# Kernel tuning notes

Hardware: AMD Instinct MI355X
Metric: run time of the kernel (lower is better)

The kernel has to match this reference:

```python
import math
import jax, jax.numpy as jnp
from jax import lax

D_MODEL = 1024
BATCH = 8
SEQ = 2048
DEPTH = 4
DEC_BATCH = 128
DEC_SEQ = 4
PAST_LEN = 8192

MIX_WIDTH = D_MODEL
GDN_HEADS = 4
GDN_HEAD_DIM = (MIX_WIDTH // 2) // GDN_HEADS
GDN_KEY = GDN_HEADS * GDN_HEAD_DIM
GDN_VAL = GDN_HEADS * GDN_HEAD_DIM
CONV_WIDTH = 4
CONV_CH = 2 * GDN_KEY + GDN_VAL
GDN_CHUNK = 64
SWA_HEADS = 8
SWA_KV_HEADS = 2
SWA_WIDTH = MIX_WIDTH - GDN_VAL
SWA_HEAD_DIM = SWA_WIDTH // SWA_HEADS
SWA_GROUP = SWA_HEADS // SWA_KV_HEADS
SWA_KV_WIDTH = SWA_KV_HEADS * SWA_HEAD_DIM
WINDOW = 128
D_FF = 2816
EPS = 1e-6
L2_EPS = 1e-6
OFF_Z = CONV_CH
OFF_B = OFF_Z + GDN_VAL
OFF_A = OFF_B + GDN_HEADS
OFF_SQ = OFF_A + GDN_HEADS
OFF_SK = OFF_SQ + SWA_WIDTH
OFF_SV = OFF_SK + SWA_KV_WIDTH
IN_COLS = OFF_SV + SWA_KV_WIDTH


def _rmsnorm(x, w):
    xf = x.astype(jnp.float32)
    y = xf * lax.rsqrt(jnp.mean(xf * xf, axis=-1, keepdims=True) + EPS)
    return (y * w.astype(jnp.float32)).astype(x.dtype)


def _swiglu(x, w_gate, w_up, w_down):
    return (jax.nn.silu(x @ w_gate) * (x @ w_up)) @ w_down


def _l2norm(x):
    return x * lax.rsqrt(jnp.sum(x * x, axis=-1, keepdims=True) + L2_EPS)


def _short_conv(u, buf, w):
    L = u.shape[1]
    full = jnp.concatenate([buf.astype(u.dtype), u], axis=1)
    out = sum(full[:, i:i + L] * w[i] for i in range(CONV_WIDTH))
    return jax.nn.silu(out), full[:, -(CONV_WIDTH - 1):]


def _gated_delta_chunked(q, k, v, g, beta, s0):
    B, L, H, DK = q.shape
    DV = v.shape[-1]
    C = min(GDN_CHUNK, L)
    pad = (-L) % C
    if pad:
        pw = ((0, 0), (0, pad), (0, 0), (0, 0))
        q, k, v = jnp.pad(q, pw), jnp.pad(k, pw), jnp.pad(v, pw)
        g, beta = jnp.pad(g, pw[:3]), jnp.pad(beta, pw[:3])
    N = (L + pad) // C

    def blk(t):
        return jnp.moveaxis(t.reshape((B, N, C, H) + t.shape[3:]), 3, 1)

    q, k, v, g, beta = blk(q), blk(k), blk(v), blk(g), blk(beta)
    gc = jnp.cumsum(g, axis=-1)
    idx = jnp.arange(C)
    causal = idx[:, None] >= idx[None, :]
    strict = idx[:, None] > idx[None, :]
    decay = jnp.exp(jnp.where(causal, gc[..., :, None] - gc[..., None, :], -jnp.inf))
    kb = k * beta[..., None]
    a_mat = jnp.where(strict, jnp.einsum('bhnid,bhnjd->bhnij', kb, k) * decay, 0.0)
    lhs = a_mat + jnp.eye(C, dtype=jnp.float32)
    rhs = jnp.concatenate([v * beta[..., None], kb * jnp.exp(gc)[..., None]], axis=-1)
    sol = lax.linalg.triangular_solve(lhs, rhs, left_side=True, lower=True, unit_diagonal=True)
    w_val, k_cum = sol[..., :DV], sol[..., DV:]
    qk = jnp.einsum('bhnid,bhnjd->bhnij', q, k) * decay
    q_dec = q * jnp.exp(gc)[..., None]
    k_dec = k * jnp.exp(gc[..., -1:] - gc)[..., None]
    c_dec = jnp.exp(gc[..., -1])
    xs = tuple(jnp.moveaxis(t, 2, 0) for t in (w_val, k_cum, qk, q_dec, k_dec, c_dec))

    def step(S, inp):
        w_i, kc_i, qk_i, qd_i, kd_i, cd_i = inp
        u = w_i - jnp.einsum('bhck,bhkv->bhcv', kc_i, S)
        o = jnp.einsum('bhck,bhkv->bhcv', qd_i, S) + jnp.einsum('bhij,bhjv->bhiv', qk_i, u)
        S = S * cd_i[..., None, None] + jnp.einsum('bhck,bhcv->bhkv', kd_i, u)
        return S, o

    s_final, o = lax.scan(step, s0, xs)
    o = jnp.moveaxis(jnp.moveaxis(o, 0, 2), 1, 3).reshape(B, N * C, H, DV)[:, :L]
    return o, s_final


def _gdn_branch(h_qkv, z, b, a, conv_buf, s0, conv_w, a_log, dt_bias, norm_w):
    B, L, _ = h_qkv.shape
    u, new_buf = _short_conv(h_qkv, conv_buf, conv_w)
    u = u.astype(jnp.float32)
    q = _l2norm(u[..., :GDN_KEY].reshape(B, L, GDN_HEADS, GDN_HEAD_DIM)) * (GDN_HEAD_DIM ** -0.5)
    k = _l2norm(u[..., GDN_KEY:2 * GDN_KEY].reshape(B, L, GDN_HEADS, GDN_HEAD_DIM))
    v = u[..., 2 * GDN_KEY:].reshape(B, L, GDN_HEADS, GDN_HEAD_DIM)
    beta = jax.nn.sigmoid(b.astype(jnp.float32))
    g = -jnp.exp(a_log.astype(jnp.float32)) * jax.nn.softplus(a.astype(jnp.float32) + dt_bias.astype(jnp.float32))
    o, s_new = _gated_delta_chunked(q, k, v, g, beta, s0.astype(jnp.float32))
    o = o * lax.rsqrt(jnp.mean(o * o, axis=-1, keepdims=True) + EPS) * norm_w.astype(jnp.float32)
    o = o * jax.nn.silu(z.astype(jnp.float32).reshape(B, L, GDN_HEADS, GDN_HEAD_DIM))
    return o.reshape(B, L, GDN_VAL).astype(h_qkv.dtype), new_buf, s_new


def _sink_attention(q, k, v, allowed, sinks):
    s = jnp.einsum('bnqhgd,bnkhd->bnhgqk', q, k).astype(jnp.float32) * (SWA_HEAD_DIM ** -0.5)
    s = jnp.where(allowed[None, :, None, None], s, -jnp.inf)
    sink = jnp.broadcast_to(sinks.astype(jnp.float32)[None, None, :, :, None, None], s.shape[:-1] + (1,))
    p = jax.nn.softmax(jnp.concatenate([s, sink], axis=-1), axis=-1)[..., :-1]
    return jnp.einsum('bnhgqk,bnkhd->bnqhgd', p.astype(v.dtype), v)


def _swa_branch(q, k, v, k_buf, v_buf, sinks, norm_w):
    B, L = q.shape[:2]
    q = q.reshape(B, L, SWA_KV_HEADS, SWA_GROUP, SWA_HEAD_DIM)
    k = k.reshape(B, L, SWA_KV_HEADS, SWA_HEAD_DIM)
    v = v.reshape(B, L, SWA_KV_HEADS, SWA_HEAD_DIM)
    sk = sinks.reshape(SWA_KV_HEADS, SWA_GROUP)
    if k_buf is None:
        N = L // WINDOW
        qb = q.reshape(B, N, WINDOW, SWA_KV_HEADS, SWA_GROUP, SWA_HEAD_DIM)

        def band(t):
            prev = jnp.concatenate([jnp.zeros_like(t[:, :WINDOW]), t[:, :L - WINDOW]], axis=1)
            shp = (B, N, WINDOW, SWA_KV_HEADS, SWA_HEAD_DIM)
            return jnp.concatenate([prev.reshape(shp), t.reshape(shp)], axis=2)

        i = jnp.arange(WINDOW)[:, None]
        j = jnp.arange(2 * WINDOW)[None, :]
        diff = i + WINDOW - j
        local = (diff >= 0) & (diff < WINDOW)
        allowed = local[None] & ((jnp.arange(N) > 0)[:, None, None] | (j >= WINDOW)[None])
        o = _sink_attention(qb, band(k), band(v), allowed, sk).reshape(B, L, SWA_WIDTH)
        buf_len = min(WINDOW, L)
        k_new, v_new = k[:, -buf_len:], v[:, -buf_len:]
    else:
        buf_len = k_buf.shape[1]
        kk = jnp.concatenate([k_buf.astype(k.dtype), k], axis=1)
        vv = jnp.concatenate([v_buf.astype(v.dtype), v], axis=1)
        i = jnp.arange(L)[:, None]
        j = jnp.arange(buf_len + L)[None, :]
        diff = buf_len + i - j
        allowed = ((diff >= 0) & (diff < WINDOW))[None]
        o = _sink_attention(q[:, None], kk[:, None], vv[:, None], allowed, sk).reshape(B, L, SWA_WIDTH)
        k_new, v_new = kk[:, -buf_len:], vv[:, -buf_len:]
    return _rmsnorm(o, norm_w), k_new, v_new


def _layer(x, conv_buf, gdn_s, k_buf, v_buf, p):
    (n1, g1, u1, d1, nm, w_in, conv_w, a_log, dt_bias, gdn_norm, sinks, swa_norm, w_out, n2, g2, u2, d2) = p
    x = x + 0.5 * _swiglu(_rmsnorm(x, n1), g1, u1, d1)
    h = _rmsnorm(x, nm) @ w_in
    gdn_o, conv_new, s_new = _gdn_branch(h[..., :OFF_Z], h[..., OFF_Z:OFF_B], h[..., OFF_B:OFF_A],
                                         h[..., OFF_A:OFF_SQ], conv_buf, gdn_s, conv_w, a_log, dt_bias, gdn_norm)
    swa_o, k_new, v_new = _swa_branch(h[..., OFF_SQ:OFF_SK], h[..., OFF_SK:OFF_SV], h[..., OFF_SV:],
                                      k_buf, v_buf, sinks, swa_norm)
    x = x + jnp.concatenate([gdn_o, swa_o], axis=-1) @ w_out
    x = x + 0.5 * _swiglu(_rmsnorm(x, n2), g2, u2, d2)
    return x, conv_new, s_new, k_new, v_new


def setup_inputs(seed: int = 0) -> dict:
    key = jax.random.key(seed)
    ks = jax.random.split(key, 32)
    f32 = jnp.float32
    nrm = lambda k, shp, s: jax.random.normal(k, shp, f32) * s
    gain = lambda k, shp: 1.0 + 0.02 * jax.random.normal(k, shp, f32)
    buf_len = min(WINDOW, PAST_LEN)
    a_init = jax.random.uniform(ks[10], (DEPTH, GDN_HEADS), f32, 1.0, 16.0)
    dt = jnp.exp(jax.random.uniform(ks[11], (DEPTH, GDN_HEADS), f32) * (math.log(0.1) - math.log(0.001)) + math.log(0.001))
    return {
        "x_prompt": nrm(ks[0], (BATCH, SEQ, D_MODEL), 1.0),
        "x_sample": nrm(ks[1], (DEC_BATCH, DEC_SEQ, D_MODEL), 1.0),
        "state_gdn_conv": nrm(ks[2], (DEPTH, DEC_BATCH, CONV_WIDTH - 1, CONV_CH), 1.0),
        "state_gdn": nrm(ks[3], (DEPTH, DEC_BATCH, GDN_HEADS, GDN_HEAD_DIM, GDN_HEAD_DIM), GDN_HEAD_DIM ** -0.5),
        "cache_swa_k": nrm(ks[4], (DEPTH, DEC_BATCH, buf_len, SWA_KV_HEADS, SWA_HEAD_DIM), 1.0),
        "cache_swa_v": nrm(ks[5], (DEPTH, DEC_BATCH, buf_len, SWA_KV_HEADS, SWA_HEAD_DIM), 1.0),
        "ffn1_norm": gain(ks[6], (DEPTH, D_MODEL)),
        "ffn1_w_gate": nrm(ks[7], (DEPTH, D_MODEL, D_FF), D_MODEL ** -0.5),
        "ffn1_w_up": nrm(ks[8], (DEPTH, D_MODEL, D_FF), D_MODEL ** -0.5),
        "ffn1_w_down": nrm(ks[9], (DEPTH, D_FF, D_MODEL), D_FF ** -0.5),
        "mix_norm": gain(ks[12], (DEPTH, D_MODEL)),
        "w_in": nrm(ks[13], (DEPTH, D_MODEL, IN_COLS), D_MODEL ** -0.5),
        "gdn_conv_w": nrm(ks[14], (DEPTH, CONV_WIDTH, CONV_CH), CONV_WIDTH ** -0.5),
        "gdn_a_log": jnp.log(a_init),
        "gdn_dt_bias": dt + jnp.log(-jnp.expm1(-dt)),
        "gdn_out_norm": gain(ks[15], (DEPTH, GDN_HEAD_DIM)),
        "swa_sinks": nrm(ks[16], (DEPTH, SWA_HEADS), 0.5),
        "swa_out_norm": gain(ks[17], (DEPTH, SWA_WIDTH)),
        "w_out": nrm(ks[18], (DEPTH, MIX_WIDTH, D_MODEL), MIX_WIDTH ** -0.5),
        "ffn2_norm": gain(ks[19], (DEPTH, D_MODEL)),
        "ffn2_w_gate": nrm(ks[20], (DEPTH, D_MODEL, D_FF), D_MODEL ** -0.5),
        "ffn2_w_up": nrm(ks[21], (DEPTH, D_MODEL, D_FF), D_MODEL ** -0.5),
        "ffn2_w_down": nrm(ks[22], (DEPTH, D_FF, D_MODEL), D_FF ** -0.5),
        "final_norm": gain(ks[23], (D_MODEL,)),
    }


def reference(x_prompt, x_sample, state_gdn_conv, state_gdn, cache_swa_k, cache_swa_v,
              ffn1_norm, ffn1_w_gate, ffn1_w_up, ffn1_w_down, mix_norm, w_in, gdn_conv_w,
              gdn_a_log, gdn_dt_bias, gdn_out_norm, swa_sinks, swa_out_norm, w_out,
              ffn2_norm, ffn2_w_gate, ffn2_w_up, ffn2_w_down, final_norm):
    xp, xs = x_prompt, x_sample
    bp = xp.shape[0]
    pc, ps, pk, pv = [], [], [], []
    sc, ss, sk, sv = [], [], [], []
    for l in range(DEPTH):
        p = (ffn1_norm[l], ffn1_w_gate[l], ffn1_w_up[l], ffn1_w_down[l], mix_norm[l], w_in[l],
             gdn_conv_w[l], gdn_a_log[l], gdn_dt_bias[l], gdn_out_norm[l], swa_sinks[l],
             swa_out_norm[l], w_out[l], ffn2_norm[l], ffn2_w_gate[l], ffn2_w_up[l], ffn2_w_down[l])
# ... rest of the reference not shown
```

## Files before the change

kernel.hip:

```cpp
#include <hip/hip_runtime.h>
#include <hip/hip_cooperative_groups.h>
#include <cstdio>
namespace cg = cooperative_groups;

#define LAS __attribute__((address_space(3)))
typedef unsigned short bf16_t;
typedef short bf16x8 __attribute__((ext_vector_type(8)));
typedef float f32x4 __attribute__((ext_vector_type(4)));
typedef float f32x2 __attribute__((ext_vector_type(2)));
typedef unsigned u32x4 __attribute__((ext_vector_type(4)));
typedef unsigned u32x2 __attribute__((ext_vector_type(2)));

constexpr int TP = 16384, TSM = 512, TT = TP + TSM, DM = 1024, FF = 2816, HC = 2816, INC = 2824;
constexpr int C_Z = 1536, C_SQ = 2048, C_SK = 2560, C_SV = 2688;
constexpr int NTHR = 512, LDS_MAIN = 131072, LDS_BYTES = LDS_MAIN + 16;
constexpr size_t E_GU = (size_t)2 * FF * DM, E_DN = (size_t)DM * FF, E_IN = (size_t)HC * DM, E_OUT = (size_t)DM * DM;
constexpr size_t O_GU1 = 0, O_DN1 = O_GU1 + E_GU, O_IN = O_DN1 + E_DN, O_OUT = O_IN + E_IN, O_GU2 = O_OUT + E_OUT, O_DN2 = O_GU2 + E_GU, WL_ELEMS = O_DN2 + E_DN;
constexpr size_t WS_W = 0;
constexpr size_t WS_X = WS_W + 4 * WL_ELEMS * 2;
constexpr size_t WS_XN = WS_X + (size_t)TT * DM * 4;
constexpr size_t WS_H = WS_XN + (size_t)TT * DM * 2;
constexpr size_t WS_O = WS_H + (size_t)TT * HC * 2;
constexpr size_t WS_G = WS_O + (size_t)TT * DM * 4;
constexpr size_t G_ITEM = 8192 * 4 + 4096;
// ... 532 lines not shown
            __builtin_amdgcn_sched_barrier(0);
#pragma unroll
            for (int c = 0; c < 16; ++c) cur[c] = nxt[c];
        }
        bf16_t* dst = tid < 128 ? wg + tid : kcg + (tid - 128);
#pragma unroll
        for (int k = 0; k < 32; ++k) { const unsigned w2 = pk2(ap[k].x, ap[k].y); dst[(2 * k) * 128] = (bf16_t)(w2 & 0xffffu); dst[(2 * k + 1) * 128] = (bf16_t)(w2 >> 16); }
    }
    __syncthreads();
}

__device__ __forceinline__ void gdn_sample(PP p, int l, int it, LAS unsigned char* lds) {
    const int tid = get_tid(), lane = tid & 63, wave = tid >> 6;
    const int hh = it & 3, b = it >> 2;
    const bf16_t* hb = (const bf16_t*)(p->ws + WS_H);
    const float* ba = (const float*)(p->ws + WS_BA);
    float* oraw = (float*)(p->ws + WS_O);
    LAS float* val = (LAS float*)lds;
    LAS float* valn = val + 4 * 384;
    LAS float* red = valn + 4 * 256;
    LAS float* kqs = red + 4 * 2 * 512;
    const int trow = TP + b * 4;
    const int dv = tid & 127, kq = tid >> 7;
    const size_t sbase = ((size_t)(l * 128 + b) * 4 + hh) * 16384 + (size_t)(32 * kq) * 128 + dv;
    if (tid < 384) {
        const int part = tid >> 7, d = tid & 127, col = part * 512 + hh * 128 + d;
        float full[7];
#pragma unroll
        for (int r = 0; r < 3; ++r) full[r] = p->in[2][((size_t)(l * 128 + b) * 3 + r) * 1536 + col];
#pragma unroll
        for (int i = 0; i < 4; ++i) full[3 + i] = bf2f(hb[(size_t)(trow + i) * HC + col]);
        float cw[4];
#pragma unroll
        for (int i = 0; i < 4; ++i) cw[i] = p->in[12][((size_t)l * 4 + i) * 1536 + col];
#pragma unroll
        for (int t = 0; t < 4; ++t) val[t * 384 + tid] = silu_f(cw[0] * full[t] + cw[1] * full[t + 1] + cw[2] * full[t + 2] + cw[3] * full[t + 3]);
#pragma unroll
        for (int r = 0; r < 3; ++r) p->out[OUT_CONV_S + ((size_t)(l * 128 + b) * 3 + r) * 1536 + col] = full[4 + r];
    }
    __syncthreads();
    {
        const int t = wave & 3, part = wave >> 2;
        const float q0 = val[t * 384 + lane], q1 = val[t * 384 + 64 + lane], k0 = val[t * 384 + 128 + lane], k1 = val[t * 384 + 192 + lane];
        const float scq = rsqrtf(wave_sum(q0 * q0 + q1 * q1) + 1e-6f) * 0.08838834764831845f, sck = rsqrtf(wave_sum(k0 * k0 + k1 * k1) + 1e-6f);
        const float dqk = wave_sum(q0 * k0 + q1 * k1);
        if (part == 0) { valn[t * 256 + lane] = q0 * scq; valn[t * 256 + 64 + lane] = q1 * scq; if (lane == 0) kqs[t] = dqk * scq * sck; }
        else { valn[t * 256 + 128 + lane] = k0 * sck; valn[t * 256 + 192 + lane] = k1 * sck; }
    }
    float dec[4], beta[4];
    {
        const float alog = -expf(p->in[13][l * 4 + hh]), dtb = p->in[14][l * 4 + hh];
#pragma unroll
        for (int t = 0; t < 4; ++t) {
            const float av = ba[(size_t)(trow + t) * 8 + 4 + hh] + dtb, bv = ba[(size_t)(trow + t) * 8 + hh];
            const float sp = av > 20.f ? av : log1pf(expf(av));
            dec[t] = expf(alog * sp); beta[t] = 1.f / (1.f + expf(-bv));
        }
    }
    __syncthreads();
    float S[32];
#pragma unroll
    for (int i = 0; i < 32; ++i) S[i] = p->in[3][sbase + (size_t)i * 128];
#pragma unroll
    for (int t = 0; t < 4; ++t) {
        const LAS float* qv = valn + t * 256 + 32 * kq; const LAS float* kv = qv + 128;
        float pk = 0.f, pq = 0.f;
#pragma unroll
        for (int i = 0; i < 32; ++i) { S[i] *= dec[t]; pk += S[i] * kv[i]; pq += S[i] * qv[i]; }
        LAS float* r0 = red + (t * 2 + 0) * 512; LAS float* r1 = red + (t * 2 + 1) * 512;
        r0[kq * 128 + dv] = pk; r1[kq * 128 + dv] = pq;
        __syncthreads();
        const float sk = (r0[dv] + r0[128 + dv]) + (r0[256 + dv] + r0[384 + dv]);
        const float u = beta[t] * (val[t * 384 + 256 + dv] - sk);
#pragma unroll
        for (int i = 0; i < 32; ++i) S[i] += kv[i] * u;
        if (kq == 0) oraw[(size_t)(trow + t) * DM + hh * 128 + dv] = ((r1[dv] + r1[128 + dv]) + (r1[256 + dv] + r1[384 + dv])) + u * kqs[t];
    }
    float* so = p->out + OUT_GDN_S + sbase;
#pragma unroll
    for (int i = 0; i < 32; ++i) so[(size_t)i * 128] = S[i];
    __syncthreads();
}

__device__ __forceinline__ void gdn_sample2(PP p, int l, int itA, int itB, LAS unsigned char* lds) {
    const int tid = get_tid(), lane = tid & 63, wave = tid >> 6;
    const bf16_t* hb = (const bf16_t*)(p->ws + WS_H);
    const float* ba = (const float*)(p->ws + WS_BA);
    float* oraw = (float*)(p->ws + WS_O);
    constexpr int ISTR = 4 * 384 + 4 * 256 + 4 * 2 * 512 + 16;
    const int dv = tid & 127, kq = tid >> 7;
    int hh[2], b[2], trow[2]; size_t sbase[2];
#pragma unroll
    for (int i = 0; i < 2; ++i) { const int it = i ? itB : itA; hh[i] = it & 3; b[i] = it >> 2; trow[i] = TP + b[i] * 4;
        sbase[i] = ((size_t)(l * 128 + b[i]) * 4 + hh[i]) * 16384 + (size_t)(32 * kq) * 128 + dv; }
    if (tid < 384) {
        const int part = tid >> 7, d = tid & 127;
        float full[2][7], cw[2][4];
#pragma unroll
        for (int i = 0; i < 2; ++i) { const int col = part * 512 + hh[i] * 128 + d;
#pragma unroll
            for (int r = 0; r < 3; ++r) full[i][r] = p->in[2][((size_t)(l * 128 + b[i]) * 3 + r) * 1536 + col];
#pragma unroll
            for (int q = 0; q < 4; ++q) full[i][3 + q] = bf2f(hb[(size_t)(trow[i] + q) * HC + col]);
#pragma unroll
            for (int q = 0; q < 4; ++q) cw[i][q] = p->in[12][((size_t)l * 4 + q) * 1536 + col]; }
#pragma unroll
        for (int i = 0; i < 2; ++i) { const int col = part * 512 + hh[i] * 128 + d; LAS float* val = (LAS float*)lds + i * ISTR;
#pragma unroll
            for (int t = 0; t < 4; ++t) val[t * 384 + tid] = silu_f(cw[i][0] * full[i][t] + cw[i][1] * full[i][t + 1] + cw[i][2] * full[i][t + 2] + cw[i][3] * full[i][t + 3]);
#pragma unroll
            for (int r = 0; r < 3; ++r) p->out[OUT_CONV_S + ((size_t)(l * 128 + b[i]) * 3 + r) * 1536 + col] = full[i][4 + r]; }
    }
    __syncthreads();
#pragma unroll
    for (int i = 0; i < 2; ++i) {
        LAS float* val = (LAS float*)lds + i * ISTR; LAS float* valn = val + 4 * 384; LAS float* kqs = valn + 4 * 256 + 4 * 2 * 512;
        const int t = wave & 3, part = wave >> 2;
        const float q0 = val[t * 384 + lane], q1 = val[t * 384 + 64 + lane], k0 = val[t * 384 + 128 + lane], k1 = val[t * 384 + 192 + lane];
        const float scq = rsqrtf(wave_sum(q0 * q0 + q1 * q1) + 1e-6f) * 0.08838834764831845f, sck = rsqrtf(wave_sum(k0 * k0 + k1 * k1) + 1e-6f);
        const float dqk = wave_sum(q0 * k0 + q1 * k1);
        if (part == 0) { valn[t * 256 + lane] = q0 * scq; valn[t * 256 + 64 + lane] = q1 * scq; if (lane == 0) kqs[t] = dqk * scq * sck; }
        else { valn[t * 256 + 128 + lane] = k0 * sck; valn[t * 256 + 192 + lane] = k1 * sck; }
    }
    float dec[2][4], beta[2][4];
#pragma unroll
    for (int i = 0; i < 2; ++i) {
        const float alog = -expf(p->in[13][l * 4 + hh[i]]), dtb = p->in[14][l * 4 + hh[i]];
#pragma unroll
        for (int t = 0; t < 4; ++t) {
            const float av = ba[(size_t)(trow[i] + t) * 8 + 4 + hh[i]] + dtb, bv = ba[(size_t)(trow[i] + t) * 8 + hh[i]];
            const float sp = av > 20.f ? av : log1pf(expf(av));
            dec[i][t] = expf(alog * sp); beta[i][t] = 1.f / (1.f + expf(-bv));
        }
    }
    __syncthreads();
    float S[2][32];
#pragma unroll
    for (int i = 0; i < 2; ++i)
#pragma unroll
        for (int q = 0; q < 32; ++q) S[i][q] = p->in[3][sbase[i] + (size_t)q * 128];
#pragma unroll
    for (int t = 0; t < 4; ++t) {
#pragma unroll
        for (int i = 0; i < 2; ++i) {
            LAS float* val = (LAS float*)lds + i * ISTR; LAS float* valn = val + 4 * 384; LAS float* red = valn + 4 * 256;
            const LAS float* qv = valn + t * 256 + 32 * kq; const LAS float* kv = qv + 128;
            float pk = 0.f, pq = 0.f;
#pragma unroll
            for (int q = 0; q < 32; ++q) { S[i][q] *= dec[i][t]; pk += S[i][q] * kv[q]; pq += S[i][q] * qv[q]; }
            red[(t * 2 + 0) * 512 + kq * 128 + dv] = pk; red[(t * 2 + 1) * 512 + kq * 128 + dv] = pq;
        }
        __syncthreads();
#pragma unroll
        for (int i = 0; i < 2; ++i) {
            LAS float* val = (LAS float*)lds + i * ISTR; LAS float* valn = val + 4 * 384; LAS float* red = valn + 4 * 256; LAS float* kqs = red + 4 * 2 * 512;
            const LAS float* kv = valn + t * 256 + 128 + 32 * kq;
            const LAS float* r0 = red + (t * 2 + 0) * 512; const LAS float* r1 = red + (t * 2 + 1) * 512;
            const float sk = (r0[dv] + r0[128 + dv]) + (r0[256 + dv] + r0[384 + dv]);
            const float u = beta[i][t] * (val[t * 384 + 256 + dv] - sk);
#pragma unroll
            for (int q = 0; q < 32; ++q) S[i][q] += kv[q] * u;
            if (kq == 0) oraw[(size_t)(trow[i] + t) * DM + hh[i] * 128 + dv] = ((r1[dv] + r1[128 + dv]) + (r1[256 + dv] + r1[384 + dv])) + u * kqs[t];
        }
    }
#pragma unroll
    for (int i = 0; i < 2; ++i) { float* so = p->out + OUT_GDN_S + sbase[i];
#pragma unroll
        for (int q = 0; q < 32; ++q) so[(size_t)q * 128] = S[i][q]; }
    __syncthreads();
}

__device__ __forceinline__ void swa_prompt(PP p, int l, int it, LAS unsigned char* lds) {
    const int tid = get_tid(), lane = tid & 63, wave = tid >> 6, fr = lane & 15, fq = lane >> 4;
    const int rr = it >> 3, pr = (rr >> 5) * 8 + (it & 7), qt = rr & 31, b = pr >> 1, kvh = pr & 1;
    const int q0 = qt * 64, kbase = q0 - 128;
    const bf16_t* hb = (const bf16_t*)(p->ws + WS_H) + (size_t)(b * 2048) * HC;
    float* oraw = (float*)(p->ws + WS_O) + (size_t)(b * 2048) * DM;
    LAS bf16_t* Ks = (LAS bf16_t*)lds;
    LAS bf16_t* VT = Ks + 192 * 72;
#pragma unroll
    for (int i = 0; i < 3; ++i) {
        const int id = tid + 512 * i, row = id >> 3, c8 = id & 7, kp = kbase + row;
        u32x4 kr4 = (u32x4){0u, 0u, 0u, 0u}, vr4 = kr4;
        if (kp >= 0) { kr4 = *(const u32x4*)(hb + (size_t)kp * HC + C_SK + kvh * 64 + c8 * 8); vr4 = *(const u32x4*)(hb + (size_t)kp * HC + C_SV + kvh * 64 + c8 * 8); }
        *(LAS u32x4*)(Ks + row * 72 + c8 * 8) = kr4;
        LAS bf16_t* vt = VT + (c8 * 8) * 200 + row;
        vt[0 * 200] = (bf16_t)(vr4.x & 0xffffu); vt[1 * 200] = (bf16_t)(vr4.x >> 16); vt[2 * 200] = (bf16_t)(vr4.y & 0xffffu); vt[3 * 200] = (bf16_t)(vr4.y >> 16);
        vt[4 * 200] = (bf16_t)(vr4.z & 0xffffu); vt[5 * 200] = (bf16_t)(vr4.z >> 16); vt[6 * 200] = (bf16_t)(vr4.w & 0xffffu); vt[7 * 200] = (bf16_t)(vr4.w >> 16);
        if (qt >= 30 && row >= 128) {
            float kf[8], vf[8]; unpack8(kr4, kf); unpack8(vr4, vf);
            const size_t o = ((size_t)(l * 8 + b) * 128 + (kp - 1920)) * 128 + kvh * 64 + c8 * 8;
            *(f32x4*)(p->out + OUT_K_P + o) = (f32x4){kf[0], kf[1], kf[2], kf[3]}; *(f32x4*)(p->out + OUT_K_P + o + 4) = (f32x4){kf[4], kf[5], kf[6], kf[7]};
            *(f32x4*)(p->out + OUT_V_P + o) = (f32x4){vf[0], vf[1], vf[2], vf[3]}; *(f32x4*)(p->out + OUT_V_P + o + 4) = (f32x4){vf[4], vf[5], vf[6], vf[7]};
        }
    }
    const int g = wave >> 1, half = wave & 1, hq = kvh * 4 + g;
    const int qrow0 = q0 + 32 * half, kl0 = 32 * half;
    bf16x8 qf[2][2];
#pragma unroll
    for (int qt2 = 0; qt2 < 2; ++qt2)
#pragma unroll
        for (int ks = 0; ks < 2; ++ks) qf[qt2][ks] = *(const bf16x8*)(hb + (size_t)(qrow0 + 16 * qt2 + fr) * HC + C_SQ + hq * 64 + ks * 32 + fq * 8);
    __syncthreads();
    f32x4 sacc[2][10];
#pragma unroll
    for (int kt = 0; kt < 10; ++kt) {
        bf16x8 kf[2];
#pragma unroll
        for (int ks = 0; ks < 2; ++ks) kf[ks] = *(const LAS bf16x8*)(Ks + (kl0 + 16 * kt + fr) * 72 + ks * 32 + fq * 8);
#pragma unroll
        for (int qt2 = 0; qt2 < 2; ++qt2) {
            f32x4 a = (f32x4){0.f, 0.f, 0.f, 0.f};
            a = __builtin_amdgcn_mfma_f32_16x16x32_bf16(kf[0], qf[qt2][0], a, 0, 0, 0);
            a = __builtin_amdgcn_mfma_f32_16x16x32_bf16(kf[1], qf[qt2][1], a, 0, 0, 0);
            sacc[qt2][kt] = a;
        }
    }
    const float sink = p->in[16][l * 8 + hq];
    float inv[2];
    bf16x8 pf[2][5];
#pragma unroll
    for (int qt2 = 0; qt2 < 2; ++qt2) {
        float m = sink;
#pragma unroll
        for (int kt = 0; kt < 10; ++kt)
#pragma unroll
            for (int r = 0; r < 4; ++r) {
                const int diff = 128 + 16 * qt2 + fr - 16 * kt - 4 * fq - r;
                const int kp = kbase + kl0 + 16 * kt + 4 * fq + r;
                const bool ok = (diff >= 0) && (diff < 128) && (kp >= 0);
                const float s = ok ? sacc[qt2][kt][r] * 0.125f : -__builtin_inff();
                sacc[qt2][kt][r] = s; m = fmaxf(m, s);
            }
        m = fmaxf(m, __shfl_xor(m, 16)); m = fmaxf(m, __shfl_xor(m, 32));
        float sum = 0.f;
#pragma unroll
        for (int kt = 0; kt < 10; ++kt)
#pragma unroll
            for (int r = 0; r < 4; ++r) { const float e = __expf(sacc[qt2][kt][r] - m); sacc[qt2][kt][r] = e; sum += e; }
        sum += __shfl_xor(sum, 16); sum += __shfl_xor(sum, 32);
        sum += __expf(sink - m);
        inv[qt2] = 1.f / sum;
#pragma unroll
        for (int s5 = 0; s5 < 5; ++s5) {
            const f32x4 a = sacc[qt2][2 * s5], c = sacc[qt2][2 * s5 + 1];
            u32x4 w; w.x = pk2(a[0], a[1]); w.y = pk2(a[2], a[3]); w.z = pk2(c[0], c[1]); w.w = pk2(c[2], c[3]);
            pf[qt2][s5] = __builtin_bit_cast(bf16x8, w);
        }
    }
#pragma unroll
    for (int dt = 0; dt < 4; ++dt) {
        f32x4 oa[2] = {(f32x4){0.f, 0.f, 0.f, 0.f}, (f32x4){0.f, 0.f, 0.f, 0.f}};
#pragma unroll
        for (int s5 = 0; s5 < 5; ++s5) {
// ... 97 lines not shown
        rqk = *(const u32x4*)(gb + 32768 + (tid >> 3) * 64 + (tid & 7) * 8);
        if (tid < 256) rw = *(const u32x4*)(gb + (tid >> 2) * 128 + 32 * vs + (tid & 3) * 8);
    };
    auto commit = [&]() {
#pragma unroll
        for (int i = 0; i < 2; ++i) { const int id = tid + 512 * i;
            *(LAS u32x4*)(kcs + (id >> 4) * 136 + (id & 15) * 8) = rk[i];
            *(LAS u32x4*)(qds + (id >> 4) * 136 + (id & 15) * 8) = rq[i];
            *(LAS u32x4*)(kdts + (id >> 3) * 72 + (id & 7) * 8) = rd[i]; }
        *(LAS u32x4*)(qks + (tid >> 3) * 72 + (tid & 7) * 8) = rqk;
        if (tid < 256) *(LAS u32x4*)(wsl + (tid >> 2) * 40 + (tid & 3) * 8) = rw;
    };
    LAS float* cds = (LAS float*)(uT + 32 * 72);
    if (tid < 32) cds[tid] = cdg[(((b * 32 + tid) << 2) + hh) * 32];
    prefetch(0);
    for (int i = tid; i < 32 * 136 / 2; i += NTHR) ((LAS unsigned*)STb)[i] = 0u;
    commit();
    f32x4 sa[2] = {(f32x4){0.f, 0.f, 0.f, 0.f}, (f32x4){0.f, 0.f, 0.f, 0.f}};
    const int I = wave >> 1, Jt = wave & 1;
    __syncthreads();
    for (int n = 0; n < 32; ++n) {
        const float cd = cds[n];
        if (n + 1 < 32) prefetch(n + 1);
        bf16x8 sfr[4];
        {
            f32x4 a = (f32x4){0.f, 0.f, 0.f, 0.f};
            bf16x8 af[4];
#pragma unroll
            for (int ks = 0; ks < 4; ++ks) { af[ks] = *(const LAS bf16x8*)(kcs + (16 * I + fr) * 136 + ks * 32 + fq * 8); sfr[ks] = *(const LAS bf16x8*)(STb + (16 * Jt + fr) * 136 + ks * 32 + fq * 8); }
            float w4[4];
#pragma unroll
            for (int r = 0; r < 4; ++r) w4[r] = bf2f(wsl[(16 * I + 4 * fq + r) * 40 + 16 * Jt + fr]);
            __builtin_amdgcn_sched_barrier(0);
#pragma unroll
            for (int ks = 0; ks < 4; ++ks) a = __builtin_amdgcn_mfma_f32_16x16x32_bf16(af[ks], sfr[ks], a, 0, 0, 0);
            float u4[4];
#pragma unroll
            for (int r = 0; r < 4; ++r) u4[r] = w4[r] - a[r];
            u32x2 w; w.x = pk2(u4[0], u4[1]); w.y = pk2(u4[2], u4[3]);
            *(LAS u32x2*)(uT + (16 * Jt + fr) * 72 + 16 * I + 4 * fq) = w;
        }
        __syncthreads();
        {
            f32x4 a = (f32x4){0.f, 0.f, 0.f, 0.f};
            bf16x8 af[6], ufo[2], kf[2], ufx[2];
#pragma unroll
            for (int ks = 0; ks < 4; ++ks) af[ks] = *(const LAS bf16x8*)(qds + (16 * I + fr) * 136 + ks * 32 + fq * 8);
#pragma unroll
            for (int ks = 0; ks < 2; ++ks) { af[4 + ks] = *(const LAS bf16x8*)(qks + (16 * I + fr) * 72 + ks * 32 + fq * 8); ufo[ks] = *(const LAS bf16x8*)(uT + (16 * Jt + fr) * 72 + ks * 32 + fq * 8); }
#pragma unroll
            for (int ks = 0; ks < 2; ++ks) { kf[ks] = *(const LAS bf16x8*)(kdts + (16 * wave + fr) * 72 + ks * 32 + fq * 8); ufx[ks] = *(const LAS bf16x8*)(uT + (16 * (Jt ^ 1) + fr) * 72 + ks * 32 + fq * 8); }
            __builtin_amdgcn_sched_barrier(0);
#pragma unroll
            for (int ks = 0; ks < 4; ++ks) a = __builtin_amdgcn_mfma_f32_16x16x32_bf16(sfr[ks], af[ks], a, 0, 0, 0);
#pragma unroll
            for (int ks = 0; ks < 2; ++ks) a = __builtin_amdgcn_mfma_f32_16x16x32_bf16(ufo[ks], af[4 + ks], a, 0, 0, 0);
            {
                f32x4 s0 = sa[0] * cd, s1 = sa[1] * cd;
#pragma unroll
                for (int ks = 0; ks < 2; ++ks) { s0 = __builtin_amdgcn_mfma_f32_16x16x32_bf16(kf[ks], ufo[ks], s0, 0, 0, 0); s1 = __builtin_amdgcn_mfma_f32_16x16x32_bf16(kf[ks], ufx[ks], s1, 0, 0, 0); }
                sa[0] = s0; sa[1] = s1;
            }
            *(f32x4*)(oraw + (size_t)(b * 2048 + n * 64 + 16 * I + fr) * DM + hh * 128 + 32 * vs + 16 * Jt + 4 * fq) = a;
        }
        __syncthreads();
#pragma unroll
        for (int j2 = 0; j2 < 2; ++j2) { u32x2 w; w.x = pk2(sa[j2][0], sa[j2][1]); w.y = pk2(sa[j2][2], sa[j2][3]);
            *(LAS u32x2*)(STb + (16 * (Jt ^ j2) + fr) * 136 + 16 * wave + 4 * fq) = w; }
        if (n + 1 < 32) commit();
        __syncthreads();
    }
    float* so = p->out + OUT_GDN_P + ((size_t)(l * 8 + b) * 4 + hh) * 16384;
#pragma unroll
    for (int j2 = 0; j2 < 2; ++j2)
#pragma unroll
        for (int r = 0; r < 4; ++r) so[(size_t)(16 * wave + 4 * fq + r) * 128 + 32 * vs + 16 * (Jt ^ j2) + fr] = sa[j2][r];
}

__device__ __forceinline__ void finalize_phase(PP p, int l, int bid, int nb) {
    const int tid = get_tid(), lane = tid & 63, wave = tid >> 6;
    const float* oraw = (const float*)(p->ws + WS_O);
    const bf16_t* hb = (const bf16_t*)(p->ws + WS_H);
    bf16_t* mix = (bf16_t*)(p->ws + WS_XN);
    float wv[16];
    {
        const float* wp = lane < 32 ? p->in[15] + l * 128 + (lane & 7) * 16 : p->in[17] + l * 512 + (lane - 32) * 16;
#pragma unroll
        for (int e = 0; e < 16; ++e) wv[e] = wp[e];
    }
    for (int kk = 0;; ++kk) {
        const int row = row_of(kk, bid, wave, nb); if (row < 0) break;
        const f32x4* op = (const f32x4*)(oraw + (size_t)row * DM + 16 * lane);
        float v[16]; float s = 0.f;
#pragma unroll
        for (int j = 0; j < 4; ++j) { const f32x4 a = op[j]; v[4 * j] = a.x; v[4 * j + 1] = a.y; v[4 * j + 2] = a.z; v[4 * j + 3] = a.w; s += (a.x * a.x + a.y * a.y) + (a.z * a.z + a.w * a.w); }
        s += __shfl_xor(s, 1); s += __shfl_xor(s, 2); s += __shfl_xor(s, 4);
        float s5 = s; s5 += __shfl_xor(s5, 8); s5 += __shfl_xor(s5, 16);
        const float rs = lane < 32 ? rsqrtf(s * (1.f / 128.f) + 1e-6f) : rsqrtf(s5 * (1.f / 512.f) + 1e-6f);
        if (lane < 32) {
            const u32x4* zp = (const u32x4*)(hb + (size_t)row * HC + C_Z + 16 * lane);
            float z[16]; { float t8[8]; unpack8(zp[0], t8);
#pragma unroll
                for (int e = 0; e < 8; ++e) z[e] = t8[e];
                unpack8(zp[1], t8);
#pragma unroll
                for (int e = 0; e < 8; ++e) z[8 + e] = t8[e]; }
#pragma unroll
            for (int e = 0; e < 16; ++e) v[e] = v[e] * rs * wv[e] * silu_f(z[e]);
        } else {
#pragma unroll
            for (int e = 0; e < 16; ++e) v[e] = v[e] * rs * wv[e];
        }
        u32x4 o0, o1;
        o0.x = pk2(v[0], v[1]); o0.y = pk2(v[2], v[3]); o0.z = pk2(v[4], v[5]); o0.w = pk2(v[6], v[7]);
        o1.x = pk2(v[8], v[9]); o1.y = pk2(v[10], v[11]); o1.z = pk2(v[12], v[13]); o1.w = pk2(v[14], v[15]);
        u32x4* mp = (u32x4*)(mix + (size_t)row * DM + 16 * lane); mp[0] = o0; mp[1] = o1;
    }
}

#define XB_TMO      128
#define XB_XCNT(j)  (256  + 64 * (j))
#define XB_XSUB(j)  (1280 + 64 * (j))
#define XB_XGEN(j)  (2304 + 64 * (j))
#define XB_TOP      3328
#define XB_TOPGEN   3392
#define XCD_BAR_WORDS 3456
#define XB_SPIN_CAP (1u << 20)
__device__ __forceinline__ unsigned xb_ld(unsigned* p)              { return __hip_atomic_load(p, __ATOMIC_RELAXED, __HIP_MEMORY_SCOPE_AGENT); }
__device__ __forceinline__ unsigned xb_add(unsigned* p, unsigned v) { return __hip_atomic_fetch_add(p, v, __ATOMIC_RELAXED, __HIP_MEMORY_SCOPE_AGENT); }
__device__ __forceinline__ unsigned xb_xcc_id() { return (unsigned)__builtin_amdgcn_s_getreg((3 << 11) | 20) & 0xFu; }
#define XB_SPIN(cond, bar) do { unsigned _sp = 0; while (cond) { __builtin_amdgcn_s_sleep(1); \
    if ((++_sp & 255u) == 0u) { if (xb_ld(&(bar)[XB_TMO])) break; if (_sp > XB_SPIN_CAP) { atomicAdd(&(bar)[XB_TMO], 1u); break; } } } } while (0)
__device__ __forceinline__ void xcd_barrier_complete(unsigned* bar, unsigned x, unsigned& nloc, unsigned& nx) {
    const unsigned G = gridDim.x * gridDim.y * gridDim.z;
    unsigned sum, cnt, mine, sp = 0u;
    for (;;) {
        sum = 0u; cnt = 0u; mine = 0u;
#pragma unroll
        for (unsigned j = 0; j < 16; ++j) { const unsigned c = xb_ld(&bar[XB_XCNT(j)]); sum += c; cnt += (c > 0u) ? 1u : 0u; mine = (j == x) ? c : mine; }
        if (sum == G) break;
        __builtin_amdgcn_s_sleep(1);
        if ((++sp & 255u) == 0u) { if (xb_ld(&bar[XB_TMO])) break; if (sp > XB_SPIN_CAP) { atomicAdd(&bar[XB_TMO], 1u); break; } }
    }
    nloc = mine > 0u ? mine : 1u; nx = cnt > 0u ? cnt : 1u;
}
__device__ __forceinline__ void xcd_barrier(unsigned* bar, volatile LAS unsigned* st) {
    asm volatile("s_waitcnt vmcnt(0)" ::: "memory");
    __syncthreads();
    if (threadIdx.x == 0) {
        const unsigned x = xb_xcc_id();
        __builtin_amdgcn_s_waitcnt(0);
        unsigned nloc = st[0], nx = st[1];
        if (nloc == 0u) { xcd_barrier_complete(bar, x, nloc, nx); st[0] = nloc; st[1] = nx; }
        const unsigned old = xb_add(&bar[XB_XSUB(x)], 1u);
        const unsigned gen = old / nloc;
        if (old + 1u == (gen + 1u) * nloc) {
            __builtin_amdgcn_fence(__ATOMIC_RELEASE, "agent");
            asm volatile("s_waitcnt vmcnt(0)" ::: "memory");
            const unsigned og = xb_add(&bar[XB_TOP], 1u);
            const unsigned tg = og / nx;
            if (og + 1u == (tg + 1u) * nx) xb_add(&bar[XB_TOPGEN], 1u);
            else XB_SPIN(xb_ld(&bar[XB_TOPGEN]) == tg, bar);
            __builtin_amdgcn_fence(__ATOMIC_ACQUIRE, "agent");
            xb_add(&bar[XB_XGEN(x)], 1u);
            asm volatile("s_waitcnt vmcnt(0)" ::: "memory");
        } else {
            XB_SPIN(xb_ld(&bar[XB_XGEN(x)]) == gen, bar);
            __builtin_amdgcn_fence(__ATOMIC_ACQUIRE, "agent");
            asm volatile("s_waitcnt vmcnt(0)" ::: "memory");
        }
    }
    __syncthreads();
}

#ifndef PROBE_A
#define PROBE_A 1
#endif
#ifndef PROBE_C
#define PROBE_C 1
#endif
__global__ void __launch_bounds__(NTHR, 2) hymba_fwd(Params pv) {
    extern __shared__ __attribute__((aligned(16))) unsigned char smem[];
    LAS unsigned char* lds = (LAS unsigned char*)smem;
    cg::grid_group grid = cg::this_grid();
    const int bid = blockIdx.x, nb = gridDim.x;
    volatile LAS unsigned* xst = (volatile LAS unsigned*)(lds + LDS_MAIN);
    if (threadIdx.x == 0) { xst[0] = 0u; xst[1] = 0u; (void)xb_add((unsigned*)(pv.ws + WS_BAR) + XB_XCNT(xb_xcc_id()), 1u); }
    __syncthreads();
    const int ph_lo = pv.ph_lo, ph_hi = pv.ph_hi;
    int ph = 0;
#define RUN (ph >= ph_lo && ph < ph_hi)
#if defined(USE_CG_SYNC)
#define SEAM() do { ++ph; if (ph > ph_lo && ph < ph_hi) grid.sync(); } while (0)
#else
#define SEAM() do { ++ph; if (ph > ph_lo && ph < ph_hi) xcd_barrier((unsigned*)(get_params()->ws + WS_BAR), xst); } while (0)
#endif
    if (RUN) { PP p = get_params(); prep_phase(p, lds, bid, nb); }
    if (ph_hi == -12345) grid.sync();
    SEAM();
#pragma unroll 1
    for (int step = 0; step < 12; ++step) {
        const int l = step / 3, ty = step % 3;
        if (step > 0) {
            if (RUN) {
                PP p = get_params();
                float* xres = (float*)(p->ws + WS_X); bf16_t* xn = (bf16_t*)(p->ws + WS_XN);
                const float* part = (const float*)(p->ws + WS_O);
                const int nsp = ty == 2 ? DM / 256 : FF / 256; const float psc = ty == 2 ? 1.f : 0.5f;
                if (ty == 1) rms_phase<1>(xres, p->in[10] + l * DM, xn, nullptr, (float*)(p->ws + WS_BA), p->in[11] + (size_t)l * DM * INC, part, nsp, psc, bid, nb);
                else rms_phase<0>(xres, p->in[ty == 0 ? 6 : 19] + l * DM, xn, nullptr, nullptr, nullptr, part, nsp, psc, bid, nb);
            }
            SEAM();
        }
        if (RUN) {
            PP p = get_params();
            const bf16_t* wl = (const bf16_t*)(p->ws + WS_W) + (size_t)l * WL_ELEMS;
            const bf16_t* xn = (const bf16_t*)(p->ws + WS_XN); bf16_t* hbuf = (bf16_t*)(p->ws + WS_H);
            if (ty == 1) {
                pg8::Gemm g{xn, wl + O_IN, DM, DM / 64}; pg8::StaticOrder S; S.init(TT, HC, nb, bid); pg8::EpiH E{hbuf, HC};
                pg8::gemm_phase(lds, g, S, E);
            } else {
                pg8::Gemm g{xn, wl + (ty == 0 ? O_GU1 : O_GU2), DM, DM / 64}; pg8::StaticOrder S; S.init(TT, 2 * FF, nb, bid); pg8::EpiGU E{hbuf};
                pg8::gemm_phase(lds, g, S, E);
            }
        }
        SEAM();
        if (ty == 1) {
            if (RUN) {
                for (int rep = 0; rep < PROBE_A; ++rep)
                for (int it = bid; it < 1024 + 512; it += nb) {
                    PP p = get_params();
                    if (it < 1024) gdn_stage_a(p, l, it, lds);
                    else if (it + nb < 1024 + 512) { gdn_sample2(p, l, it - 1024, it + nb - 1024, lds); it += nb; }
                    else gdn_sample(p, l, it - 1024, lds);
                }
            }
            SEAM();
            if (RUN) {
                if (bid < 128 || nb < 256) { for (int rep = 0; rep < PROBE_C; ++rep) for (int c = bid; c < 128; c += nb) { PP p = get_params(); gdn_chain(p, l, c, lds); __syncthreads(); } }
                const int sb = nb >= 256 ? bid - 128 : bid, sn = nb >= 256 ? nb - 128 : nb;
                if (sb >= 0) for (int it = sb; it < 512 + 256; it += sn) {
                    PP p = get_params();
                    if (it < 512) swa_prompt(p, l, it, lds);
                    else swa_sample(p, l, it - 512, lds);
                }
            }
            SEAM();
            if (RUN) { PP p = get_params(); finalize_phase(p, l, bid, nb); }
            SEAM();
        }
        if (RUN) {
            PP p = get_params();
            const bf16_t* wl = (const bf16_t*)(p->ws + WS_W) + (size_t)l * WL_ELEMS;
            float* xres = (float*)(p->ws + WS_X);
            const bf16_t* A = ty == 1 ? (const bf16_t*)(p->ws + WS_XN) : (const bf16_t*)(p->ws + WS_H); const bf16_t* Bt = wl + (ty == 0 ? O_DN1 : ty == 1 ? O_OUT : O_DN2);
            const int K = ty == 1 ? DM : FF; const float scale = ty == 1 ? 1.f : 0.5f;
            {
                pg8::Gemm g{A, Bt, K, K / 64}; pg8::StaticOrder S; S.init(TP, DM, nb, bid); pg8::EpiRes E{xres, scale};
                pg8::gemm_phase(lds, g, S, E);
            }
            {
                pg8::Gemm g{A, Bt, K, 4}; pg8::SplitOrder S{TP / 256, TSM / 256, DM / 256, K / 256, 512, nb, bid}; pg8::EpiPart E{(float*)(p->ws + WS_O)};
                pg8::gemm_phase(lds, g, S, E);
            }
        }
        SEAM();
    }
    if (RUN) { PP p = get_params(); rms_phase<2>((float*)(p->ws + WS_X), p->in[23], nullptr, p->out + OUT_Y, nullptr, nullptr, (const float*)(p->ws + WS_O), FF / 256, 0.5f, bid, nb); }
#undef RUN
#undef SEAM
}

extern "C" void kernel_launch(void* const* d_in, const int* in_sizes, int n_in, void* d_out, int out_size, void* d_ws, size_t ws_size, hipStream_t stream) {
    static int grid = 0;
    if (grid == 0) {
        if (n_in != 24 || (size_t)out_size != OUT_END || ws_size < WS_END) { fprintf(stderr, "kernel_launch: unexpected shapes (n_in %d out %d ws %zu need %zu)\n", n_in, out_size, ws_size, (size_t)WS_END); grid = -1; return; }
        int dev = 0, cus = 0, per_cu = 0;
        (void)hipGetDevice(&dev); (void)hipDeviceGetAttribute(&cus, hipDeviceAttributeMultiprocessorCount, dev);
        (void)hipFuncSetAttribute((const void*)hymba_fwd, hipFuncAttributeMaxDynamicSharedMemorySize, LDS_BYTES);
        (void)hipOccupancyMaxActiveBlocksPerMultiprocessor(&per_cu, (const void*)hymba_fwd, NTHR, LDS_BYTES);
        (void)hipGetLastError();
        if (per_cu < 1) fprintf(stderr, "kernel_launch: occupancy query says %d blocks per CU\n", per_cu);
        grid = cus;
    }
    if (grid < 0) return;
    Params p{};
    for (int i = 0; i < 24; ++i) p.in[i] = (const float*)d_in[i];
    p.out = (float*)d_out; p.ws = (unsigned char*)d_ws; p.ph_lo = 0; p.ph_hi = 1 << 20;
    void* args[] = {&p};
    (void)hipMemsetAsync((char*)d_ws + WS_BAR, 0, 16384, stream);
    hipError_t e = hipLaunchCooperativeKernel((const void*)hymba_fwd, dim3(grid), dim3(NTHR), args, LDS_BYTES, stream);
    if (e != hipSuccess) fprintf(stderr, "cooperative launch failed: %s (grid %d)\n", hipGetErrorString(e), grid);
}
```

Baseline: 4.343 ms.

## Drop paired GDN sample path and prefetch rows in finalize norm with coalesced layout

Removes the gdn_sample2 routine that handled two decode items per block, so every decode GDN item now goes through the single-item gdn_sample. The finalize phase is rewritten so each lane handles strided 4-wide chunks instead of 16 contiguous elements, which gives coalesced global loads and stores. It also software-prefetches the next row's output into registers while the current row is being processed. The intent is to cut memory latency and uncoalesced traffic in the normalization/gating epilogue. The cost is possibly lower per-block work overlap in the GDN sample stage.

New measurement: 4.337 ms. No clear change (-0.1%).

```diff
diff --git a/kernel.hip b/kernel.hip
--- a/kernel.hip
+++ b/kernel.hip
@@ -638,94 +638,6 @@
     __syncthreads();
 }
 
-__device__ __forceinline__ void gdn_sample2(PP p, int l, int itA, int itB, LAS unsigned char* lds) {
-    const int tid = get_tid(), lane = tid & 63, wave = tid >> 6;
-    const bf16_t* hb = (const bf16_t*)(p->ws + WS_H);
-    const float* ba = (const float*)(p->ws + WS_BA);
-    float* oraw = (float*)(p->ws + WS_O);
-    constexpr int ISTR = 4 * 384 + 4 * 256 + 4 * 2 * 512 + 16;
-    const int dv = tid & 127, kq = tid >> 7;
-    int hh[2], b[2], trow[2]; size_t sbase[2];
-#pragma unroll
-    for (int i = 0; i < 2; ++i) { const int it = i ? itB : itA; hh[i] = it & 3; b[i] = it >> 2; trow[i] = TP + b[i] * 4;
-        sbase[i] = ((size_t)(l * 128 + b[i]) * 4 + hh[i]) * 16384 + (size_t)(32 * kq) * 128 + dv; }
-    if (tid < 384) {
-        const int part = tid >> 7, d = tid & 127;
-        float full[2][7], cw[2][4];
-#pragma unroll
-        for (int i = 0; i < 2; ++i) { const int col = part * 512 + hh[i] * 128 + d;
-#pragma unroll
-            for (int r = 0; r < 3; ++r) full[i][r] = p->in[2][((size_t)(l * 128 + b[i]) * 3 + r) * 1536 + col];
-#pragma unroll
-            for (int q = 0; q < 4; ++q) full[i][3 + q] = bf2f(hb[(size_t)(trow[i] + q) * HC + col]);
-#pragma unroll
-            for (int q = 0; q < 4; ++q) cw[i][q] = p->in[12][((size_t)l * 4 + q) * 1536 + col]; }
-#pragma unroll
-        for (int i = 0; i < 2; ++i) { const int col = part * 512 + hh[i] * 128 + d; LAS float* val = (LAS float*)lds + i * ISTR;
-#pragma unroll
-            for (int t = 0; t < 4; ++t) val[t * 384 + tid] = silu_f(cw[i][0] * full[i][t] + cw[i][1] * full[i][t + 1] + cw[i][2] * full[i][t + 2] + cw[i][3] * full[i][t + 3]);
-#pragma unroll
-            for (int r = 0; r < 3; ++r) p->out[OUT_CONV_S + ((size_t)(l * 128 + b[i]) * 3 + r) * 1536 + col] = full[i][4 + r]; }
-    }
-    __syncthreads();
-#pragma unroll
-    for (int i = 0; i < 2; ++i) {
-        LAS float* val = (LAS float*)lds + i * ISTR; LAS float* valn = val + 4 * 384; LAS float* kqs = valn + 4 * 256 + 4 * 2 * 512;
-        const int t = wave & 3, part = wave >> 2;
-        const float q0 = val[t * 384 + lane], q1 = val[t * 384 + 64 + lane], k0 = val[t * 384 + 128 + lane], k1 = val[t * 384 + 192 + lane];
-        const float scq = rsqrtf(wave_sum(q0 * q0 + q1 * q1) + 1e-6f) * 0.08838834764831845f, sck = rsqrtf(wave_sum(k0 * k0 + k1 * k1) + 1e-6f);
-        const float dqk = wave_sum(q0 * k0 + q1 * k1);
-        if (part == 0) { valn[t * 256 + lane] = q0 * scq; valn[t * 256 + 64 + lane] = q1 * scq; if (lane == 0) kqs[t] = dqk * scq * sck; }
-        else { valn[t * 256 + 128 + lane] = k0 * sck; valn[t * 256 + 192 + lane] = k1 * sck; }
-    }
-    float dec[2][4], beta[2][4];
-#pragma unroll
-    for (int i = 0; i < 2; ++i) {
-        const float alog = -expf(p->in[13][l * 4 + hh[i]]), dtb = p->in[14][l * 4 + hh[i]];
-#pragma unroll
-        for (int t = 0; t < 4; ++t) {
-            const float av = ba[(size_t)(trow[i] + t) * 8 + 4 + hh[i]] + dtb, bv = ba[(size_t)(trow[i] + t) * 8 + hh[i]];
-            const float sp = av > 20.f ? av : log1pf(expf(av));
-            dec[i][t] = expf(alog * sp); beta[i][t] = 1.f / (1.f + expf(-bv));
-        }
-    }
-    __syncthreads();
-    float S[2][32];
-#pragma unroll
-    for (int i = 0; i < 2; ++i)
-#pragma unroll
-        for (int q = 0; q < 32; ++q) S[i][q] = p->in[3][sbase[i] + (size_t)q * 128];
-#pragma unroll
-    for (int t = 0; t < 4; ++t) {
-#pragma unroll
-        for (int i = 0; i < 2; ++i) {
-            LAS float* val = (LAS float*)lds + i * ISTR; LAS float* valn = val + 4 * 384; LAS float* red = valn + 4 * 256;
-            const LAS float* qv = valn + t * 256 + 32 * kq; const LAS float* kv = qv + 128;
-            float pk = 0.f, pq = 0.f;
-#pragma unroll
-            for (int q = 0; q < 32; ++q) { S[i][q] *= dec[i][t]; pk += S[i][q] * kv[q]; pq += S[i][q] * qv[q]; }
-            red[(t * 2 + 0) * 512 + kq * 128 + dv] = pk; red[(t * 2 + 1) * 512 + kq * 128 + dv] = pq;
-        }
-        __syncthreads();
-#pragma unroll
-        for (int i = 0; i < 2; ++i) {
-            LAS float* val = (LAS float*)lds + i * ISTR; LAS float* valn = val + 4 * 384; LAS float* red = valn + 4 * 256; LAS float* kqs = red + 4 * 2 * 512;
-            const LAS float* kv = valn + t * 256 + 128 + 32 * kq;
-            const LAS float* r0 = red + (t * 2 + 0) * 512; const LAS float* r1 = red + (t * 2 + 1) * 512;
-            const float sk = (r0[dv] + r0[128 + dv]) + (r0[256 + dv] + r0[384 + dv]);
-            const float u = beta[i][t] * (val[t * 384 + 256 + dv] - sk);
-#pragma unroll
-            for (int q = 0; q < 32; ++q) S[i][q] += kv[q] * u;
-            if (kq == 0) oraw[(size_t)(trow[i] + t) * DM + hh[i] * 128 + dv] = ((r1[dv] + r1[128 + dv]) + (r1[256 + dv] + r1[384 + dv])) + u * kqs[t];
-        }
-    }
-#pragma unroll
-    for (int i = 0; i < 2; ++i) { float* so = p->out + OUT_GDN_S + sbase[i];
-#pragma unroll
-        for (int q = 0; q < 32; ++q) so[(size_t)q * 128] = S[i][q]; }
-    __syncthreads();
-}
-
 __device__ __forceinline__ void swa_prompt(PP p, int l, int it, LAS unsigned char* lds) {
     const int tid = get_tid(), lane = tid & 63, wave = tid >> 6, fr = lane & 15, fq = lane >> 4;
     const int rr = it >> 3, pr = (rr >> 5) * 8 + (it & 7), qt = rr & 31, b = pr >> 1, kvh = pr & 1;
@@ -989,39 +901,43 @@
     const float* oraw = (const float*)(p->ws + WS_O);
     const bf16_t* hb = (const bf16_t*)(p->ws + WS_H);
     bf16_t* mix = (bf16_t*)(p->ws + WS_XN);
-    float wv[16];
+    const f32x4 wg = *(const f32x4*)(p->in[15] + l * 128 + 4 * (lane & 31));
+    const f32x4 ws2 = *(const f32x4*)(p->in[17] + l * 512 + 4 * lane), ws3 = *(const f32x4*)(p->in[17] + l * 512 + 256 + 4 * lane);
+    f32x4 nv[4];
     {
-        const float* wp = lane < 32 ? p->in[15] + l * 128 + (lane & 7) * 16 : p->in[17] + l * 512 + (lane - 32) * 16;
-#pragma unroll
-        for (int e = 0; e < 16; ++e) wv[e] = wp[e];
+        const int r0 = row_of(0, bid, wave, nb);
+        if (r0 >= 0) { const f32x4* q = (const f32x4*)(oraw + (size_t)r0 * DM) + lane;
+#pragma unroll
+            for (int jj = 0; jj < 4; ++jj) nv[jj] = q[64 * jj]; }
     }
     for (int kk = 0;; ++kk) {
         const int row = row_of(kk, bid, wave, nb); if (row < 0) break;
-        const f32x4* op = (const f32x4*)(oraw + (size_t)row * DM + 16 * lane);
-        float v[16]; float s = 0.f;
-#pragma unroll
-        for (int j = 0; j < 4; ++j) { const f32x4 a = op[j]; v[4 * j] = a.x; v[4 * j + 1] = a.y; v[4 * j + 2] = a.z; v[4 * j + 3] = a.w; s += (a.x * a.x + a.y * a.y) + (a.z * a.z + a.w * a.w); }
-        s += __shfl_xor(s, 1); s += __shfl_xor(s, 2); s += __shfl_xor(s, 4);
-        float s5 = s; s5 += __shfl_xor(s5, 8); s5 += __shfl_xor(s5, 16);
-        const float rs = lane < 32 ? rsqrtf(s * (1.f / 128.f) + 1e-6f) : rsqrtf(s5 * (1.f / 512.f) + 1e-6f);
-        if (lane < 32) {
-            const u32x4* zp = (const u32x4*)(hb + (size_t)row * HC + C_Z + 16 * lane);
-            float z[16]; { float t8[8]; unpack8(zp[0], t8);
-#pragma unroll
-                for (int e = 0; e < 8; ++e) z[e] = t8[e];
-                unpack8(zp[1], t8);
-#pragma unroll
-                for (int e = 0; e < 8; ++e) z[8 + e] = t8[e]; }
-#pragma unroll
-            for (int e = 0; e < 16; ++e) v[e] = v[e] * rs * wv[e] * silu_f(z[e]);
-        } else {
-#pragma unroll
-            for (int e = 0; e < 16; ++e) v[e] = v[e] * rs * wv[e];
-        }
-        u32x4 o0, o1;
-        o0.x = pk2(v[0], v[1]); o0.y = pk2(v[2], v[3]); o0.z = pk2(v[4], v[5]); o0.w = pk2(v[6], v[7]);
-        o1.x = pk2(v[8], v[9]); o1.y = pk2(v[10], v[11]); o1.z = pk2(v[12], v[13]); o1.w = pk2(v[14], v[15]);
-        u32x4* mp = (u32x4*)(mix + (size_t)row * DM + 16 * lane); mp[0] = o0; mp[1] = o1;
+        f32x4 v[4];
+#pragma unroll
+        for (int jj = 0; jj < 4; ++jj) v[jj] = nv[jj];
+        const u32x2 z0 = *((const u32x2*)(hb + (size_t)row * HC + C_Z) + lane), z1 = *((const u32x2*)(hb + (size_t)row * HC + C_Z + 256) + lane);
+        const int rnext = row_of(kk + 1, bid, wave, nb);
+        if (rnext >= 0) { const f32x4* q = (const f32x4*)(oraw + (size_t)rnext * DM) + lane;
+#pragma unroll
+            for (int jj = 0; jj < 4; ++jj) nv[jj] = q[64 * jj]; }
+        float s0 = (v[0].x * v[0].x + v[0].y * v[0].y) + (v[0].z * v[0].z + v[0].w * v[0].w);
+        float s1 = (v[1].x * v[1].x + v[1].y * v[1].y) + (v[1].z * v[1].z + v[1].w * v[1].w);
+        float s2 = ((v[2].x * v[2].x + v[2].y * v[2].y) + (v[2].z * v[2].z + v[2].w * v[2].w)) + ((v[3].x * v[3].x + v[3].y * v[3].y) + (v[3].z * v[3].z + v[3].w * v[3].w));
+#pragma unroll
+        for (int o = 1; o < 32; o <<= 1) { s0 += __shfl_xor(s0, o); s1 += __shfl_xor(s1, o); s2 += __shfl_xor(s2, o); }
+        s2 += __shfl_xor(s2, 32);
+        const float r0s = rsqrtf(s0 * (1.f / 128.f) + 1e-6f), r1s = rsqrtf(s1 * (1.f / 128.f) + 1e-6f), r2s = rsqrtf(s2 * (1.f / 512.f) + 1e-6f);
+        const f32x4 zz0 = (f32x4){bflo(z0.x), bfhi(z0.x), bflo(z0.y), bfhi(z0.y)}, zz1 = (f32x4){bflo(z1.x), bfhi(z1.x), bflo(z1.y), bfhi(z1.y)};
+        f32x4 o0 = v[0] * r0s * wg, o1 = v[1] * r1s * wg;
+#pragma unroll
+        for (int e = 0; e < 4; ++e) { o0[e] *= silu_f(zz0[e]); o1[e] *= silu_f(zz1[e]); }
+        const f32x4 o2 = v[2] * r2s * ws2, o3 = v[3] * r2s * ws3;
+        u32x2* mp = (u32x2*)(mix + (size_t)row * DM) + lane;
+        u32x2 q;
+        q.x = pk2(o0.x, o0.y); q.y = pk2(o0.z, o0.w); mp[0] = q;
+        q.x = pk2(o1.x, o1.y); q.y = pk2(o1.z, o1.w); mp[64] = q;
+        q.x = pk2(o2.x, o2.y); q.y = pk2(o2.z, o2.w); mp[128] = q;
+        q.x = pk2(o3.x, o3.y); q.y = pk2(o3.z, o3.w); mp[192] = q;
     }
 }
 
@@ -1138,7 +1054,6 @@
                 for (int it = bid; it < 1024 + 512; it += nb) {
                     PP p = get_params();
                     if (it < 1024) gdn_stage_a(p, l, it, lds);
-                    else if (it + nb < 1024 + 512) { gdn_sample2(p, l, it - 1024, it + nb - 1024, lds); it += nb; }
                     else gdn_sample(p, l, it - 1024, lds);
                 }
             }
```
